# Performance work log

Hardware: AMD Instinct MI355X
Metric: run time of the kernel (lower is better)

Reference implementation:

```python
"""Hybrid autoregressive decoder layer with Hymba-style parallel head groups.

Per layer (pre-RMSNorm everywhere, one shared residual stream):
  h = h + 1/2 * SwiGLU_1(RMSNorm(h))                      (macaron half-step FFN)
  n = RMSNorm(h); u = n @ W_in                            (single combined input projection)
      columns of u are partitioned into two head groups:
        differential attention: 4 heads, q/k = 2 x 64 per head, v = 128 per head
        RWKV-7 time mixing:     8 heads of 64 (r, k, v) + decay / in-context-rate / gate LoRA inputs
  h = h + concat(diff_attn, rwkv7) @ W_out                (single output projection)
  h = h + 1/2 * SwiGLU_2(RMSNorm(h))                      (macaron half-step FFN)
16 learned meta tokens are prepended before the first layer and dropped at the end.

Inputs: x (BATCH, SEQ, D_MODEL) float32; meta_tokens (16, D_MODEL); all other
parameters carry a leading DEPTH axis.  Output: (BATCH, SEQ, D_MODEL).
"""
import math
import jax
import jax.numpy as jnp
from jax import lax

D_MODEL = 1024
BATCH = 2
SEQ = 8192
DEPTH = 1

N_META = 16
Q_BLOCK = 128
ROPE_THETA = 500000.0
NORM_EPS = 1e-6
DA_HEADS = 4
DA_QK_DIM = 64
DA_V_DIM = 2 * DA_QK_DIM
DA_WIDTH = DA_HEADS * DA_V_DIM
DA_QK_WIDTH = DA_HEADS * 2 * DA_QK_DIM
ROPE_DIM = DA_QK_DIM // 4
RW_HEAD = 64
RW_WIDTH = D_MODEL - DA_WIDTH
RW_HEADS = RW_WIDTH // RW_HEAD
D_DECAY_LORA = 64
D_AAA_LORA = 64
D_GATE_LORA = 160
GN_EPS = 64e-5
MIX_WIDTH = DA_WIDTH + RW_WIDTH
DA_IN = 2 * DA_QK_WIDTH + DA_WIDTH
RW_IN = 3 * RW_WIDTH + D_DECAY_LORA + D_AAA_LORA + D_GATE_LORA
N_IN = DA_IN + RW_IN
D_FF = 2816


def rms_norm(x, g, eps=NORM_EPS):
    xf = x.astype(jnp.float32)
    y = xf * lax.rsqrt(jnp.mean(xf * xf, axis=-1, keepdims=True) + eps)
    return (y * g.astype(jnp.float32)).astype(x.dtype)


def swiglu(x, w_gate, w_up, w_down):
    return (jax.nn.silu(x @ w_gate) * (x @ w_up)) @ w_down


def rope_tables(length):
    pos = jnp.arange(length, dtype=jnp.float32)
    inv_freq = ROPE_THETA ** (-jnp.arange(0, ROPE_DIM, 2, dtype=jnp.float32) / ROPE_DIM)
    ang = pos[:, None] * inv_freq[None, :]
    return jnp.cos(ang), jnp.sin(ang)


def apply_partial_rope(x, cos, sin):
    half = ROPE_DIM // 2
    c = cos[None, :, None, None, :].astype(x.dtype)
    s = sin[None, :, None, None, :].astype(x.dtype)
    x1, x2, rest = x[..., :half], x[..., half:ROPE_DIM], x[..., ROPE_DIM:]
    return jnp.concatenate([x1 * c - x2 * s, x2 * c + x1 * s, rest], axis=-1)


def token_shift(u, mix):
    prev = jnp.pad(u, ((0, 0), (1, 0), (0, 0)))[:, :-1]
    return u + (prev - u) * mix


def diff_attention(q, k, v, q_norm, k_norm, lq1, lk1, lq2, lk2, subln, cos, sin, lam_init):
    B, L, _ = q.shape
    q = q.reshape(B, L, DA_HEADS, 2, DA_QK_DIM)
    k = k.reshape(B, L, DA_HEADS, 2, DA_QK_DIM)
    v = v.reshape(B, L, DA_HEADS, DA_V_DIM)
    q = apply_partial_rope(rms_norm(q, q_norm), cos, sin)
    k = apply_partial_rope(rms_norm(k, k_norm), cos, sin)
    f32 = jnp.float32
    lam = (jnp.exp(jnp.sum(lq1.astype(f32) * lk1.astype(f32)))
           - jnp.exp(jnp.sum(lq2.astype(f32) * lk2.astype(f32))) + lam_init)
    kh = jnp.transpose(k, (0, 2, 3, 1, 4))
    vh = jnp.transpose(v, (0, 2, 1, 3))
    nb = L // Q_BLOCK
    qb = jnp.transpose(q, (0, 2, 3, 1, 4)).reshape(B, DA_HEADS, 2, nb, Q_BLOCK, DA_QK_DIM)
    qb = jnp.transpose(qb, (3, 0, 1, 2, 4, 5))
    kpos = jnp.arange(L)
    scale = DA_QK_DIM ** -0.5

    def one_block(args):
        q_blk, bi = args
        s = jnp.einsum('bhcqd,bhckd->bhcqk', q_blk, kh, preferred_element_type=f32) * scale
        qpos = bi * Q_BLOCK + jnp.arange(Q_BLOCK)
        s = jnp.where(kpos[None, :] <= qpos[:, None], s, -jnp.inf)
        p = jax.nn.softmax(s, axis=-1)
        attn = p[:, :, 0] - lam * p[:, :, 1]
        return jnp.einsum('bhqk,bhkd->bhqd', attn.astype(vh.dtype), vh)

    o = lax.map(one_block, (qb, jnp.arange(nb)))
    o = jnp.transpose(o, (1, 0, 3, 2, 4)).reshape(B, L, DA_HEADS, DA_V_DIM)
    o = rms_norm(o, subln) * (1.0 - lam_init)
    return o.reshape(B, L, DA_WIDTH)


def rwkv7_time_mix(r, k, v, w_lo, a_lo, g_lo, w0, w2, a0, a2, g2, k_k, k_a, r_k, ln_w, ln_b):
    B, L, C = r.shape
    f32 = jnp.float32

    def heads(t):
        return t.astype(f32).reshape(B, L, RW_HEADS, RW_HEAD)

    w_log = -jax.nn.softplus(-(w0 + jnp.tanh(w_lo) @ w2).astype(f32)) - 0.5
    decay = jnp.exp(-jnp.exp(w_log))
    a = jax.nn.sigmoid((a0 + a_lo @ a2).astype(f32))
    g = jax.nn.sigmoid(g_lo) @ g2
    kk = heads(k * k_k)
    kk = kk / jnp.maximum(jnp.linalg.norm(kk, axis=-1, keepdims=True), 1e-12)
    k = k.astype(f32) * (1.0 + (a - 1.0) * k_a.astype(f32))
    rh, kh, vh, wh, ah = heads(r), heads(k), heads(v), heads(decay), heads(a)
    a_neg = -kk
    b_vec = kk * ah

    def step(S, inp):
        r_t, w_t, k_t, v_t, an_t, b_t = inp
        sa = jnp.einsum('bhvk,bhk->bhv', S, an_t)
        S = S * w_t[:, :, None, :] + sa[..., None] * b_t[:, :, None, :] + v_t[..., None] * k_t[:, :, None, :]
        return S, jnp.einsum('bhvk,bhk->bhv', S, r_t)

    def seq_major(t):
        return jnp.swapaxes(t, 0, 1)

    S0 = jnp.zeros((B, RW_HEADS, RW_HEAD, RW_HEAD), f32)
    _, y = lax.scan(step, S0, (seq_major(rh), seq_major(wh), seq_major(kh),
                                seq_major(vh), seq_major(a_neg), seq_major(b_vec)))
    y = seq_major(y)
    mu = jnp.mean(y, axis=-1, keepdims=True)
    var = jnp.mean(jnp.square(y - mu), axis=-1, keepdims=True)
    y = ((y - mu) * lax.rsqrt(var + GN_EPS)).reshape(B, L, C) * ln_w.astype(f32) + ln_b.astype(f32)
    bonus = jnp.sum(rh * kh * r_k.astype(f32), axis=-1, keepdims=True) * vh
    out = (y + bonus.reshape(B, L, C)) * g.astype(f32)
    return out.astype(r.dtype)


def setup_inputs(seed: int = 0) -> dict:
    key = jax.random.key(seed)
    ks = jax.random.split(key, 32)
    f = jnp.float32

    def nrm(k, shape, scale):
        return jax.random.normal(k, shape, f) * scale

    def gain(k, shape):
        return 1.0 + 0.02 * jax.random.normal(k, shape, f)

    Dp = DEPTH
    ratio = jnp.arange(RW_WIDTH, dtype=f) / (RW_WIDTH - 1)
    w0_base = -7.0 + 5.0 * ratio ** 0.85 + 0.5
    return {
        "x": nrm(ks[0], (BATCH, SEQ, D_MODEL), 1.0),
        "meta_tokens": nrm(ks[1], (N_META, D_MODEL), 1.0),
        "ffn1_norm": gain(ks[2], (Dp, D_MODEL)),
        "ffn1_w_gate": nrm(ks[3], (Dp, D_MODEL, D_FF), D_MODEL ** -0.5),
        "ffn1_w_up": nrm(ks[4], (Dp, D_MODEL, D_FF), D_MODEL ** -0.5),
        "ffn1_w_down": nrm(ks[5], (Dp, D_FF, D_MODEL), D_FF ** -0.5),
        "mix_norm": gain(ks[6], (Dp, D_MODEL)),
        "w_in": nrm(ks[7], (Dp, D_MODEL, N_IN), D_MODEL ** -0.5),
        "da_q_norm": gain(ks[8], (Dp, DA_QK_DIM)),
        "da_k_norm": gain(ks[9], (Dp, DA_QK_DIM)),
        "da_lambda_q1": nrm(ks[10], (Dp, DA_QK_DIM), 0.1),
        "da_lambda_k1": nrm(ks[11], (Dp, DA_QK_DIM), 0.1),
        "da_lambda_q2": nrm(ks[12], (Dp, DA_QK_DIM), 0.1),
        "da_lambda_k2": nrm(ks[13], (Dp, DA_QK_DIM), 0.1),
        "da_subln": gain(ks[14], (Dp, DA_V_DIM)),
        "rw_shift_mix": jax.random.uniform(ks[15], (Dp, RW_IN), f),
        "rw_w0": w0_base[None, :] + nrm(ks[16], (Dp, RW_WIDTH), 0.1),
        "rw_w2": nrm(ks[17], (Dp, D_DECAY_LORA, RW_WIDTH), 0.1 * D_DECAY_LORA ** -0.5),
        "rw_a0": nrm(ks[18], (Dp, RW_WIDTH), 0.1),
        "rw_a2": nrm(ks[19], (Dp, D_AAA_LORA, RW_WIDTH), 0.1 * D_AAA_LORA ** -0.5),
        "rw_g2": nrm(ks[20], (Dp, D_GATE_LORA, RW_WIDTH), D_GATE_LORA ** -0.5),
        "rw_k_k": 0.85 + nrm(ks[21], (Dp, RW_WIDTH), 0.02),
        "rw_k_a": 1.0 + nrm(ks[22], (Dp, RW_WIDTH), 0.02),
        "rw_r_k": nrm(ks[23], (Dp, RW_HEADS, RW_HEAD), 0.1),
        "rw_ln_w": gain(ks[24], (Dp, RW_WIDTH)),
        "rw_ln_b": nrm(ks[25], (Dp, RW_WIDTH), 0.02),
        "w_out": nrm(ks[26], (Dp, MIX_WIDTH, D_MODEL), MIX_WIDTH ** -0.5),
        "ffn2_norm": gain(ks[27], (Dp, D_MODEL)),
        "ffn2_w_gate": nrm(ks[28], (Dp, D_MODEL, D_FF), D_MODEL ** -0.5),
        "ffn2_w_up": nrm(ks[29], (Dp, D_MODEL, D_FF), D_MODEL ** -0.5),
        "ffn2_w_down": nrm(ks[30], (Dp, D_FF, D_MODEL), D_FF ** -0.5),
    }


def reference(x, meta_tokens, ffn1_norm, ffn1_w_gate, ffn1_w_up, ffn1_w_down, mix_norm, w_in,
              da_q_norm, da_k_norm, da_lambda_q1, da_lambda_k1, da_lambda_q2, da_lambda_k2, da_subln,
              rw_shift_mix, rw_w0, rw_w2, rw_a0, rw_a2, rw_g2, rw_k_k, rw_k_a, rw_r_k, rw_ln_w, rw_ln_b,
              w_out, ffn2_norm, ffn2_w_gate, ffn2_w_up, ffn2_w_down):
    B, T, _ = x.shape
    L = N_META + T
    L_pad = -(-L // Q_BLOCK) * Q_BLOCK
    meta = jnp.broadcast_to(meta_tokens.astype(x.dtype)[None], (B, N_META, D_MODEL))
    h = jnp.concatenate([meta, x], axis=1)
    h = jnp.pad(h, ((0, 0), (0, L_pad - L), (0, 0)))
    cos, sin = rope_tables(L_pad)
    rw_splits = [RW_WIDTH, 2 * RW_WIDTH, 3 * RW_WIDTH,
                 3 * RW_WIDTH + D_DECAY_LORA, 3 * RW_WIDTH + D_DECAY_LORA + D_AAA_LORA]
    for l in range(DEPTH):
        lam_init = 0.8 - 0.6 * math.exp(-0.3 * l)
        h = h + 0.5 * swiglu(rms_norm(h, ffn1_norm[l]), ffn1_w_gate[l], ffn1_w_up[l], ffn1_w_down[l])
        n = rms_norm(h, mix_norm[l])
        u = n @ w_in[l]
        u_da, u_rw = u[..., :DA_IN], u[..., DA_IN:]
        q, k, v = jnp.split(u_da, [DA_QK_WIDTH, 2 * DA_QK_WIDTH], axis=-1)
        u_rw = token_shift(u_rw, rw_shift_mix[l])
        r_rw, k_rw, v_rw, w_lo, a_lo, g_lo = jnp.split(u_rw, rw_splits, axis=-1)
        o_da = diff_attention(q, k, v, da_q_norm[l], da_k_norm[l], da_lambda_q1[l], da_lambda_k1[l],
                              da_lambda_q2[l], da_lambda_k2[l], da_subln[l], cos, sin, lam_init)
        o_rw = rwkv7_time_mix(r_rw, k_rw, v_rw, w_lo, a_lo, g_lo, rw_w0[l], rw_w2[l], rw_a0[l],
                              rw_a2[l], rw_g2[l], rw_k_k[l], rw_k_a[l], rw_r_k[l], rw_ln_w[l], rw_ln_b[l])
        h = h + jnp.concatenate([o_da, o_rw], axis=-1) @ w_out[l]
        h = h + 0.5 * swiglu(rms_norm(h, ffn2_norm[l]), ffn2_w_gate[l], ffn2_w_up[l], ffn2_w_down[l])
    return h[:, N_META:L]
```

## Files before the change

kernel.hip:

```cpp
#include <hip/hip_runtime.h>
#include <hip/hip_cooperative_groups.h>
#include <cstdio>
#include <cstdint>
namespace cg = cooperative_groups;
namespace pg8 {
#define PG8_LAS __attribute__((address_space(3)))
typedef unsigned short bf16_t;
typedef short bf16x8 __attribute__((ext_vector_type(8)));
typedef float f32x4 __attribute__((ext_vector_type(4)));
typedef unsigned u32x4 __attribute__((ext_vector_type(4)));
constexpr int BM = 256, BK = 64, HALF = 128, HTB = HALF * BK * 2  , STAGE_BYTES = 8 * HTB, NXCD = 8, WGM = 8;

__host__ __device__ __forceinline__ int lds_byte(int r, int c) { const int st = (r >> 4) * 2 + (c >> 5), rr = r & 15, cc = c & 31, ob = rr * 64 + cc * 2; return st * 1024 + (ob ^ (((ob >> 9) & 1) << 5)); }
__host__ __device__ __forceinline__ void stage_rc(int b, int& R, int& C) { const int st = b / 1024, sb = b % 1024, swz = sb ^ (((sb >> 9) & 1) << 5); R = (st >> 1) * 16 + swz / 64; C = (st & 1) * 32 + (swz % 64) / 2; }
__host__ __device__ __forceinline__ int perm32(int rho) { const int n = rho >> 4, i = rho & 15; return 8 * (i >> 2) + 4 * n + (i & 3); }

struct Unit { int pm, pn; };
struct Gemm { const bf16_t* A; const bf16_t* Bt; int M, N, K; };

struct StaticOrder {
    int nM, nN, nwg, G, c;
    __host__ __device__ void init(int M, int N, int G_, int c_) { nM = M / BM; nN = N / BM; nwg = nM * nN; G = G_; c = c_; }
    __host__ __device__ bool next(int i, Unit& u) const {
        const long L = (long)i * G + c; if (L >= nwg) return false;
// ... 112 lines not shown
    if constexpr (!ALIGN_EPI) { if (wr == 0) PG8_BAR; }
    PG8_BAR;
    if constexpr (Epi::AFTER_DRAIN) { E.fused(acc, cur, wr, wc, fr, fq, lds, wid, lane); S.done(cur); }
#undef PG8_SA
#undef PG8_SB
#undef PG8_STAGE
#undef PG8_LDA
#undef PG8_LDB
#undef PG8_MMA
#undef PG8_WAIT_V
#undef PG8_WAIT_L
#undef PG8_BAR
#undef PG8_SCHED
}
}
#define PG8_SP2 true
#define PG8_ALIGN true
#define LAS __attribute__((address_space(3)))
typedef unsigned short bf16;
typedef short bf16x8 __attribute__((ext_vector_type(8)));
typedef short s16x4 __attribute__((ext_vector_type(4)));
typedef float f32x4 __attribute__((ext_vector_type(4)));
typedef float f32x2 __attribute__((ext_vector_type(2)));
typedef float f32x16 __attribute__((ext_vector_type(16)));
typedef unsigned u32x4 __attribute__((ext_vector_type(4)));
typedef unsigned u32x2 __attribute__((ext_vector_type(2)));

constexpr int NWAVES = 8, NTHR = 512;
constexpr int BATCH = 2, T = 8192, D = 1024, FF = 2816, NMETA = 16, LP = 8208, M = BATCH * T, PR = BATCH * LP;
constexpr int NIN = 3360, NINP = 3584, DAW = 1536, RWW = 1824, VP = 8256;
constexpr float NORM_EPS = 1e-6f, GN_EPS = 64e-5f;
constexpr size_t MiB = 1u << 20;
constexpr size_t WS_XB = 0, WS_T = 32 * MiB, WS_URW = 32 * MiB, WS_UDA = 90 * MiB, WS_Y = 90 * MiB;
constexpr size_t WS_Q = 139 * MiB, QKV_BYTES = (size_t)BATCH * 4 * VP * 128 * 2, WS_K = WS_Q + QKV_BYTES, WS_VT = WS_K + QKV_BYTES;
constexpr size_t WS_W1A = 139 * MiB, WS_W1D = 150 * MiB, WS_WIN = 156 * MiB, WS_XB2 = 106 * MiB  , WS_TC = 139 * MiB  , WS_W2A = 122 * MiB, WS_W2D = 133 * MiB;
constexpr size_t WS_E = 188 * MiB, WS_A = 205 * MiB, WS_G = 222 * MiB;
constexpr size_t WS_WOUT = 239 * MiB, WS_LORA = 241 * MiB, WS_SMALL = 242 * MiB, WS_END = 244 * MiB;
static_assert(WS_VT + QKV_BYTES <= WS_E && (size_t)PR * RWW * 2 <= (WS_UDA - WS_URW) && (size_t)PR * DAW * 2 <= (WS_Q - WS_UDA) && (size_t)PR * 512 * 2 <= 17 * MiB, "ws map");
static_assert(WS_TC + (size_t)(M / 2) * FF * 2 <= WS_E && WS_Y + (size_t)M * 512 * 2 <= WS_XB2 && WS_XB2 + (size_t)(M / 2) * D * 2 <= WS_W2A, "tail ws map");
constexpr size_t SM_SSQ0 = 0, SM_SSQ1 = 65536, SM_SSQ2 = 131072, SM_BETA = 196608  , SM_XBM = 786432, SM_XBM2 = 819200, SM_TM = 851968  , SM_SSQM0 = 950272, SM_SSQM1 = 950528, SM_MISC = 950784;
constexpr int SUBW = 3584;
constexpr size_t SM_BAR = 983040;

__device__ __forceinline__ unsigned f2bf(float f) { unsigned u = __builtin_bit_cast(unsigned, f); return (u + 0x7fffu + ((u >> 16) & 1u)) >> 16; }
typedef __bf16 bf16x2_t __attribute__((ext_vector_type(2)));
__device__ __forceinline__ unsigned pk2(float lo, float hi) { const f32x2 v = {lo, hi}; return __builtin_bit_cast(unsigned, __builtin_convertvector(v, bf16x2_t)); }
__device__ __forceinline__ float bf2f(unsigned short b) { return __builtin_bit_cast(float, (unsigned)b << 16); }
__device__ __forceinline__ float bflo(unsigned w) { return __builtin_bit_cast(float, w << 16); }
__device__ __forceinline__ float bfhi(unsigned w) { return __builtin_bit_cast(float, w & 0xffff0000u); }
__device__ __forceinline__ float wave_sum(float v) {
#pragma unroll
    for (int o = 1; o < 64; o <<= 1) v += __shfl_xor(v, o);
    return v;
}
__device__ __forceinline__ float sigmoidf_(float x) { return __builtin_amdgcn_rcpf(1.0f + __expf(-x)); }
__device__ __forceinline__ u32x4 pack8(const float* v) { u32x4 w; w.x = pk2(v[0], v[1]); w.y = pk2(v[2], v[3]); w.z = pk2(v[4], v[5]); w.w = pk2(v[6], v[7]); return w; }
__device__ __forceinline__ void unpack8(u32x4 w, float* v) { v[0] = bflo(w.x); v[1] = bfhi(w.x); v[2] = bflo(w.y); v[3] = bfhi(w.y); v[4] = bflo(w.z); v[5] = bfhi(w.z); v[6] = bflo(w.w); v[7] = bfhi(w.w); }

struct Args {
    const float* in[31];
    float* out; unsigned char* ws;
};
enum { I_X = 0, I_META, I_F1N, I_F1G, I_F1U, I_F1D, I_MIXN, I_WIN, I_QN, I_KN, I_LQ1, I_LK1, I_LQ2, I_LK2, I_SUBLN, I_SHIFT, I_W0, I_W2, I_A0, I_A2, I_G2, I_KK, I_KA, I_RK, I_LNW, I_LNB, I_WOUT,
       I_F2N, I_F2G, I_F2U, I_F2D };

__device__ __forceinline__ int amap_tile(int k, int half) { return (k < 16 ? k : k + 16) + 16 * half; }
__device__ __forceinline__ int cmap_tile(int pm, int half) { const int p = pm - 16 * half; return p < 16 ? p : p - 16; }
struct EpiSwiglu {
    static constexpr bool PERM = true, AFTER_DRAIN = false;
    bf16* Tout; const float* ssq; int half, mode;
    __device__ __forceinline__ void operator()(const pg8::f32x4 (&acc)[2][2][4][2], const pg8::Unit& u, int wr, int wc, int fr, int fq) const {
        const int tA = mode == 1 ? amap_tile(u.pm, half) : u.pm;
        const int row0 = u.pm * 256 + wr * 64 + fr, row0A = tA * 256 + wr * 64 + fr, hc0 = u.pn * 128 + wc * 32 + 8 * fq;
#pragma unroll
        for (int ai = 0; ai < 2; ++ai)
#pragma unroll
            for (int m = 0; m < 4; ++m) {
                const int row = row0 + ai * 128 + m * 16;
                const float rs = rsqrtf(ssq[row0A + ai * 128 + m * 16] * (1.0f / D) + NORM_EPS);
                float t[8];
#pragma unroll
                for (int n = 0; n < 2; ++n)
#pragma unroll
                    for (int e = 0; e < 4; ++e) { const float g = acc[ai][0][m][n][e] * rs, up = acc[ai][1][m][n][e] * rs; t[4 * n + e] = g * sigmoidf_(g) * up; }
                *(u32x4*)(Tout + (size_t)row * FF + hc0) = pack8(t);
            }
    }
};
struct EpiRes {
    static constexpr bool PERM = true, AFTER_DRAIN = false;
    const float* base; float* out; bf16* xb; float* ssq; float scale; int half, mode;
    __device__ __forceinline__ void operator()(const pg8::f32x4 (&acc)[2][2][4][2], const pg8::Unit& u, int wr, int wc, int fr, int fq) const {
        const int tA = mode == 2 ? amap_tile(u.pm, half) : u.pm, tC = mode == 1 ? cmap_tile(u.pm, half) : u.pm;
        const int row0 = tA * 256 + wr * 64 + fr, row0C = tC * 256 + wr * 64 + fr, col0 = u.pn * 256 + wc * 32 + 8 * fq;
#pragma unroll
        for (int ai = 0; ai < 2; ++ai)
#pragma unroll
            for (int m = 0; m < 4; ++m) {
                const int row = row0 + ai * 128 + m * 16, rowC = row0C + ai * 128 + m * 16; float s = 0.f;
#pragma unroll
                for (int bj = 0; bj < 2; ++bj) {
                    const size_t o = (size_t)row * D + col0 + bj * 128, oC = (size_t)rowC * D + col0 + bj * 128;
                    const f32x4 b0 = *(const f32x4*)(base + o), b1 = *(const f32x4*)(base + o + 4);
                    const f32x4 h0 = b0 + acc[ai][bj][m][0] * scale, h1 = b1 + acc[ai][bj][m][1] * scale;
                    *(f32x4*)(out + o) = h0; *(f32x4*)(out + o + 4) = h1;
                    if (xb) { u32x4 w; w.x = pk2(h0[0], h0[1]); w.y = pk2(h0[2], h0[3]); w.z = pk2(h1[0], h1[1]); w.w = pk2(h1[2], h1[3]); *(u32x4*)(xb + oC) = w; }
                    s += (h0[0] * h0[0] + h0[1] * h0[1]) + (h0[2] * h0[2] + h0[3] * h0[3]) + (h1[0] * h1[0] + h1[1] * h1[1]) + (h1[2] * h1[2] + h1[3] * h1[3]);
                }
                if (ssq) { s += __shfl_xor(s, 16); s += __shfl_xor(s, 32); if (fq == 0) atomicAdd(ssq + row, s); }
            }
    }
};
struct HalfOrder {
    pg8::StaticOrder so; int half, actual;
    __device__ __forceinline__ void init(int N, int G_, int c_, int half_, int actual_) { so.init(M / 2, N, G_, c_); half = half_; actual = actual_; }
    __device__ __forceinline__ bool next(int i, pg8::Unit& u) const { if (!so.next(i, u)) return false; if (actual) u.pm = amap_tile(u.pm, half); return true; }
    __device__ __forceinline__ void a_ready(const pg8::Unit&) const {}
    __device__ __forceinline__ void done(const pg8::Unit&) const {}
};
struct EpiU {
    static constexpr bool PERM = true, AFTER_DRAIN = false;
    bf16* uda; bf16* urw; const float* ssq;
    __device__ __forceinline__ void operator()(const pg8::f32x4 (&acc)[2][2][4][2], const pg8::Unit& u, int wr, int wc, int fr, int fq) const {
        const int row0 = u.pm * 256 + wr * 64 + fr, col0 = u.pn * 256 + wc * 32 + 8 * fq;
#pragma unroll
        for (int ai = 0; ai < 2; ++ai)
#pragma unroll
            for (int m = 0; m < 4; ++m) {
                const int row = row0 + ai * 128 + m * 16;
                const int pr = (row >> 13) * LP + NMETA + (row & 8191);
                const float rs = rsqrtf(ssq[row] * (1.0f / D) + NORM_EPS);
#pragma unroll
                for (int bj = 0; bj < 2; ++bj) {
                    const int c = col0 + bj * 128;
                    if (c < NIN) {
                        float t[8];
#pragma unroll
                        for (int n = 0; n < 2; ++n)
#pragma unroll
                            for (int e = 0; e < 4; ++e) t[4 * n + e] = acc[ai][bj][m][n][e] * rs;
                        bf16* dst = (c < DAW) ? (uda + (size_t)pr * DAW + c) : (urw + (size_t)pr * RWW + (c - DAW));
                        *(u32x4*)dst = pack8(t);
                    }
                }
            }
    }
};

// ... 98 lines not shown
    __syncthreads();
    if (threadIdx.x == 0) {
        unsigned* bar = b.bar;
        __builtin_amdgcn_s_waitcnt(0);
        unsigned nloc = b.st[0], nx = b.st[1];
        if (nloc == 0u) { xcd_barrier_complete(bar, b.x, nloc, nx, gsz ? gsz : gridDim.x); b.st[0] = nloc; b.st[1] = nx; }
        const unsigned old = xb_add(&bar[XB_XSUB(b.x)], 1u);
        const unsigned gen = old / nloc;
        if (old + 1u == (gen + 1u) * nloc) {
            __builtin_amdgcn_fence(__ATOMIC_RELEASE, "agent");
            asm volatile("s_waitcnt vmcnt(0)" ::: "memory");
            const unsigned og = xb_add(&bar[XB_TOP], 1u);
            const unsigned tg = og / nx;
            if (og + 1u == (tg + 1u) * nx) xb_add(&bar[XB_TOPGEN], 1u);
            else XB_SPIN(xb_ld(&bar[XB_TOPGEN]) == tg, bar);
            __builtin_amdgcn_fence(__ATOMIC_ACQUIRE, "agent");
            xb_add(&bar[XB_XGEN(b.x)], 1u);
            asm volatile("s_waitcnt vmcnt(0)" ::: "memory");
        } else {
            XB_SPIN(xb_ld(&bar[XB_XGEN(b.x)]) == gen, bar);
            __builtin_amdgcn_fence(__ATOMIC_ACQUIRE, "agent");
            asm volatile("s_waitcnt vmcnt(0)" ::: "memory");
        }
    }
    __syncthreads();
}

__device__ __forceinline__ void p6_half(const bf16* URW, const bf16* Ab, const bf16* Gb, const bf16* Y, bf16* XB, const float* mixp, const float* ka, const float* rk, const float* lnwp, const float* lnbp,
                                        int half, int wi, int nw, int lane) {
    const int c0 = 8 * lane;
    float mr[8], mk[8], mv[8], kac[8], rkc[8], lnw[8], lnb[8];
#pragma unroll
    for (int j = 0; j < 8; ++j) { mr[j] = mixp[c0 + j]; mk[j] = mixp[512 + c0 + j]; mv[j] = mixp[1024 + c0 + j]; kac[j] = ka[c0 + j]; rkc[j] = rk[c0 + j]; lnw[j] = lnwp[c0 + j]; lnb[j] = lnbp[c0 + j]; }
    for (int r = wi; r < M / 2; r += nw) {
        const int m = amap_tile(r >> 8, half) * 256 + (r & 255);
        const int b = m >> 13, t = m & 8191, pr = b * LP + NMETA + t;
        const bf16* cur = URW + (size_t)pr * RWW + c0; const bf16* prv = cur - RWW;
        float rc[8], rp[8], kc[8], kp[8], vc[8], vp[8], a8[8], g8[8], y[8];
        unpack8(*(const u32x4*)cur, rc); unpack8(*(const u32x4*)prv, rp); unpack8(*(const u32x4*)(cur + 512), kc); unpack8(*(const u32x4*)(prv + 512), kp);
        unpack8(*(const u32x4*)(cur + 1024), vc); unpack8(*(const u32x4*)(prv + 1024), vp);
        unpack8(*(const u32x4*)(Ab + (size_t)pr * 512 + c0), a8); unpack8(*(const u32x4*)(Gb + (size_t)pr * 512 + c0), g8);
        unpack8(*(const u32x4*)(Y + (size_t)m * 512 + c0), y);
        float s = 0.f, beta = 0.f;
#pragma unroll
        for (int j = 0; j < 8; ++j) { s += y[j]; const float r_ = rc[j] + (rp[j] - rc[j]) * mr[j], k_ = kc[j] + (kp[j] - kc[j]) * mk[j]; beta += r_ * (k_ * (1.0f + (a8[j] - 1.0f) * kac[j])) * rkc[j]; }
        s += __shfl_xor(s, 1); s += __shfl_xor(s, 2); s += __shfl_xor(s, 4);
        beta += __shfl_xor(beta, 1); beta += __shfl_xor(beta, 2); beta += __shfl_xor(beta, 4);
        const float mu = s * (1.0f / 64); float q = 0.f;
#pragma unroll
        for (int j = 0; j < 8; ++j) { y[j] -= mu; q += y[j] * y[j]; }
        q += __shfl_xor(q, 1); q += __shfl_xor(q, 2); q += __shfl_xor(q, 4);
        const float rstd = rsqrtf(q * (1.0f / 64) + GN_EPS);
        float o[8];
#pragma unroll
        for (int j = 0; j < 8; ++j) { const float v_ = vc[j] + (vp[j] - vc[j]) * mv[j]; o[j] = (y[j] * rstd * lnw[j] + lnb[j] + beta * v_) * g8[j]; }
        *(u32x4*)(XB + (size_t)m * D + 512 + c0) = pack8(o);
    }
}
#define TAIL_HALF(HALF_, GS_, CI_, BAR1_, BAR2_, BAR3_) do { \
        p6_half(URW, Ab, Gb, Y, XB, args.in[I_SHIFT], args.in[I_KA], args.in[I_RK], args.in[I_LNW], args.in[I_LNB], (HALF_), (CI_) * NWAVES + wave, (GS_) * NWAVES, lane); \
        BAR1_; \
        { pg8::Gemm g{XB, WOUT, M / 2, D, D}; HalfOrder S; S.init(D, (GS_), (CI_), (HALF_), 1); EpiRes E{out, out, XB2, ssq2, 1.0f, (HALF_), 1}; \
          pg8::gemm_phase<EpiRes, HalfOrder, PG8_ALIGN, PG8_SP2>(lds, g, S, E); } \
        BAR2_; \
        { pg8::Gemm g{XB2, W2A, M / 2, 2 * FF, D}; HalfOrder S; S.init(2 * FF, (GS_), (CI_), (HALF_), 0); EpiSwiglu E{TC, ssq2, (HALF_), 1}; \
          pg8::gemm_phase<EpiSwiglu, HalfOrder, PG8_ALIGN, PG8_SP2>(lds, g, S, E); } \
        BAR3_; \
        { pg8::Gemm g{TC, W2D, M / 2, D, FF}; HalfOrder S; S.init(D, (GS_), (CI_), (HALF_), 0); EpiRes E{out, out, nullptr, nullptr, 0.5f, (HALF_), 2}; \
          pg8::gemm_phase<EpiRes, HalfOrder, PG8_ALIGN, PG8_SP2>(lds, g, S, E); } \
    } while (0)
__device__ __forceinline__ void sub_barrier(unsigned* ctr, unsigned target) {
    asm volatile("s_waitcnt vmcnt(0)" ::: "memory");
    __syncthreads();
    if (threadIdx.x == 0) {
        __builtin_amdgcn_fence(__ATOMIC_RELEASE, "agent"); asm volatile("s_waitcnt vmcnt(0)" ::: "memory");
        __hip_atomic_fetch_add(ctr, 1u, __ATOMIC_RELAXED, __HIP_MEMORY_SCOPE_AGENT);
        unsigned sp = 0;
        while (__hip_atomic_load(ctr, __ATOMIC_RELAXED, __HIP_MEMORY_SCOPE_AGENT) < target) { __builtin_amdgcn_s_sleep(2); if (++sp > (1u << 22)) break; }
        __builtin_amdgcn_fence(__ATOMIC_ACQUIRE, "agent"); asm volatile("s_waitcnt vmcnt(0)" ::: "memory");
    }
    __syncthreads();
}
__device__ __forceinline__ void wait_flag(unsigned* ctr, unsigned target) {
    if (threadIdx.x == 0) {
        unsigned sp = 0;
        while (__hip_atomic_load(ctr, __ATOMIC_RELAXED, __HIP_MEMORY_SCOPE_AGENT) < target) { __builtin_amdgcn_s_sleep(4); if (++sp > (1u << 22)) break; }
        __builtin_amdgcn_fence(__ATOMIC_ACQUIRE, "agent"); asm volatile("s_waitcnt vmcnt(0)" ::: "memory");
    }
    __syncthreads();
}
constexpr int LDS_BYTES = 147456;
constexpr int ATT_KB = 64 * 272, ATT_VB = 128 * 136, ATT_BUF = ATT_KB + ATT_VB;
constexpr int LDS_MISC = 143360;
constexpr int SCAN_STEP_F = 384, SCAN_CH = 32;

__global__ void __launch_bounds__(NTHR, 2) fwd_kernel(Args args) {
    extern __shared__ __attribute__((aligned(16))) unsigned char lds_raw[];
    LAS unsigned char* lds = (LAS unsigned char*)lds_raw;
    const int tid = threadIdx.x, lane = tid & 63, wave = __builtin_amdgcn_readfirstlane(tid >> 6);
    const int G = gridDim.x, bx = blockIdx.x;
    const int gw = bx * NWAVES + wave, NGW = G * NWAVES;
    unsigned char* ws = args.ws;
// ... 195 lines not shown
#pragma unroll
                    for (int j = 0; j < 8; ++j) { float v = c8[j] + (p8[j] - c8[j]) * mixp[col + j];
                        if (s < 2) v = tanhf(v); else if (s >= 4) v = sigmoidf_(v);
                        c8[j] = v; }
                    const u32x4 w = pack8(c8); const bf16x8 f = __builtin_bit_cast(bf16x8, w);
                    if (s < 2) Aw[s] = f; else if (s < 4) Aa[s - 2] = f; else Ag[s - 4] = f;
                }
                for (int cb = cb0; cb < cb0 + 16; ++cb) {
                    const int n = cb * 16 + r16;
                    f32x4 aw = {0.f, 0.f, 0.f, 0.f}, aa = aw, ag = aw;
#pragma unroll
                    for (int s = 0; s < 2; ++s) { aw = mfma16(Aw[s], *(const bf16x8*)(W2T + n * 64 + 32 * s + 8 * q4), aw); aa = mfma16(Aa[s], *(const bf16x8*)(A2T + n * 64 + 32 * s + 8 * q4), aa); }
#pragma unroll
                    for (int s = 0; s < 5; ++s) ag = mfma16(Ag[s], *(const bf16x8*)(G2T + n * 160 + 32 * s + 8 * q4), ag);
                    const float w0 = args.in[I_W0][n], a0 = args.in[I_A0][n];
#pragma unroll
                    for (int e = 0; e < 4; ++e) {
                        const size_t o = (size_t)(rg * 16 + 4 * q4 + e) * 512 + n;
                        Eb[o] = (bf16)f2bf(0.6065306597126334f * sigmoidf_(w0 + aw[e]));
                        Ab[o] = (bf16)f2bf(sigmoidf_(a0 + aa[e]));
                        Gb[o] = (bf16)f2bf(ag[e]);
                    }
                }
            }
        }
    }
    xcd_barrier(xbar);

    {
        if (bx < 64) {
            const int chain = bx >> 2, quarter = bx & 3, b = chain >> 3, h = chain & 7;
            constexpr int SC2 = 16, OPF = 320, NC2 = LP / SC2;
            static_assert(NC2 * SC2 == LP && (NC2 & 1) == 1, "chunking");
            LAS float* OP = (LAS float*)lds;
            LAS unsigned short* RB = (LAS unsigned short*)(lds + 40960);
            LAS unsigned char* SP = lds + 45056;
            if (wave >= 4) {
                const int lw = wave - 4, li = lane >> 4, lq = lane & 15, c4 = h * 64 + 4 * lq;
                const float* mixp = args.in[I_SHIFT];
                const f32x4 mix_r = *(const f32x4*)(mixp + c4), mix_k = *(const f32x4*)(mixp + 512 + c4), mix_v = *(const f32x4*)(mixp + 1024 + c4);
                const f32x4 kkc = *(const f32x4*)(args.in[I_KK] + c4), kac = *(const f32x4*)(args.in[I_KA] + c4);
                struct LSet { u32x2 rc, rp, kc, kp, vc, vp, e, a; float iv; };
                LSet s0, s1;
                const bf16* ubase = URW + (size_t)b * LP * RWW + c4; const bf16* ebase = Eb + (size_t)b * LP * 512 + c4; const bf16* abase = Ab + (size_t)b * LP * 512 + c4; const float* ibase = INV + (size_t)b * LP * 8 + h;
                bf16* ybase = Y + (size_t)b * T * 512 + h * 64 + 16 * quarter + 4 * (lane >> 4);
                unsigned* halfflag = (unsigned*)(sm + SM_BAR) + SUBW + 64 * 7;
#define UNPK4_(w_) ((f32x4){bflo((w_).x), bfhi((w_).x), bflo((w_).y), bfhi((w_).y)})
#define SCAN_LOAD(S_, c_) do { const int p_ = (c_) * SC2 + 4 * lw + li; const int pm_ = p_ > 0 ? p_ - 1 : 0; const bf16* u_ = ubase + (size_t)p_ * RWW; const bf16* um_ = ubase + (size_t)pm_ * RWW; \
        S_.rc = *(const u32x2*)u_; S_.kc = *(const u32x2*)(u_ + 512); S_.vc = *(const u32x2*)(u_ + 1024); S_.rp = *(const u32x2*)um_; S_.kp = *(const u32x2*)(um_ + 512); S_.vp = *(const u32x2*)(um_ + 1024); \
        S_.e = *(const u32x2*)(ebase + (size_t)p_ * 512); S_.a = *(const u32x2*)(abase + (size_t)p_ * 512); S_.iv = ibase[(size_t)p_ * 8]; } while (0)
#define SCAN_PROC(S_, c_) do { const int p_ = (c_) * SC2 + 4 * lw + li; const float pz_ = p_ == 0 ? 0.f : 1.f;     \
        const f32x4 rc_ = UNPK4_(S_.rc), kc_ = UNPK4_(S_.kc), vc_ = UNPK4_(S_.vc), rp_ = UNPK4_(S_.rp) * pz_, kq_ = UNPK4_(S_.kp) * pz_, vp_ = UNPK4_(S_.vp) * pz_, e_ = UNPK4_(S_.e), a_ = UNPK4_(S_.a); \
        const f32x4 r_ = rc_ + (rp_ - rc_) * mix_r, k_ = kc_ + (kq_ - kc_) * mix_k, v_ = vc_ + (vp_ - vc_) * mix_v; \
        const f32x4 kk_ = k_ * kkc * S_.iv, kpv_ = k_ * ((a_ - 1.0f) * kac + 1.0f); \
        const f32x4 w_ = {__expf(-e_.x), __expf(-e_.y), __expf(-e_.z), __expf(-e_.w)}; \
        LAS float* dst_ = OP + ((c_) & 1) * (SC2 * OPF) + (4 * lw + li) * OPF + 4 * lq; \
        *(LAS f32x4*)dst_ = w_; *(LAS f32x4*)(dst_ + 64) = -kk_; *(LAS f32x4*)(dst_ + 128) = kk_ * a_; *(LAS f32x4*)(dst_ + 192) = kpv_; *(LAS f32x4*)(dst_ + 256) = v_; \
        *(LAS u32x2*)(RB + ((c_) & 1) * (SC2 * 64) + (4 * lw + li) * 64 + 4 * lq) = (u32x2){pk2(r_.x, r_.y), pk2(r_.z, r_.w)}; } while (0)
#define SCAN_YPASS(c_) do { _Pragma("unroll") for (int i_ = 0; i_ < 4; ++i_) { const int st_ = 4 * lw + i_, p_ = (c_) * SC2 + st_; \
        const LAS unsigned char* sp_ = SP + ((c_) & 1) * 36864 + (st_ * 16 + (lane & 15)) * 144 + 16 * (lane >> 4); const LAS unsigned short* rb_ = RB + ((c_) & 1) * (SC2 * 64) + st_ * 64 + 8 * (lane >> 4); \
        f32x4 acc_ = {0.f, 0.f, 0.f, 0.f}; \
        acc_ = mfma16(*(const LAS bf16x8*)sp_, *(const LAS bf16x8*)rb_, acc_); acc_ = mfma16(*(const LAS bf16x8*)(sp_ + 64), *(const LAS bf16x8*)(rb_ + 32), acc_); \
        if ((lane & 15) == 0 && p_ >= NMETA) *(u32x2*)(ybase + (size_t)(p_ - NMETA) * 512) = (u32x2){pk2(acc_.x, acc_.y), pk2(acc_.z, acc_.w)}; } } while (0)
                SCAN_LOAD(s0, 0); SCAN_LOAD(s1, 1); SCAN_PROC(s0, 0); SCAN_LOAD(s0, 2);
                __syncthreads();
                for (int c = 0; c < NC2; c += 2) {
                    if (c == 258 && wave == 4 && lane == 0) {
                        __builtin_amdgcn_fence(__ATOMIC_RELEASE, "agent"); asm volatile("s_waitcnt vmcnt(0)" ::: "memory");
                        __hip_atomic_fetch_add(halfflag, 1u, __ATOMIC_RELAXED, __HIP_MEMORY_SCOPE_AGENT);
                    }
                    if (c >= 1) SCAN_YPASS(c - 1);
                    if (c + 1 < NC2) { SCAN_PROC(s1, c + 1); if (c + 3 < NC2) SCAN_LOAD(s1, c + 3); }
                    __syncthreads();
                    if (c + 1 < NC2) {
                        SCAN_YPASS(c);
                        if (c == 256) asm volatile("s_waitcnt vmcnt(0)" ::: "memory");
                        if (c + 2 < NC2) { SCAN_PROC(s0, c + 2); if (c + 4 < NC2) SCAN_LOAD(s0, c + 4); }
                        __syncthreads();
                    }
                }
                SCAN_YPASS(NC2 - 1);
#undef SCAN_LOAD
#undef UNPK4_
#undef SCAN_PROC
#undef SCAN_YPASS
            } else {
                const int rr = lane >> 4, kq = lane & 15, vrow = 16 * quarter + 4 * wave + rr;
                f32x4 S = {0.f, 0.f, 0.f, 0.f};
                __builtin_amdgcn_s_setprio(3);
                __syncthreads();
                for (int c = 0; c < NC2; ++c) {
                    const LAS float* cb = OP + (c & 1) * (SC2 * OPF);
                    LAS unsigned char* spw = SP + (c & 1) * 36864 + (4 * wave + rr) * 144 + 8 * kq;
                    f32x4 w = ((const LAS f32x4*)cb)[kq], an = ((const LAS f32x4*)(cb + 64))[kq], bv = ((const LAS f32x4*)(cb + 128))[kq], kp = ((const LAS f32x4*)(cb + 192))[kq];
                    float vv = cb[256 + vrow];
#define SB_ __builtin_amdgcn_sched_barrier(0)
#pragma unroll
                    for (int st = 0; st < SC2; ++st) {
                        const bool more = st + 1 < SC2;
                        const LAS float* sp = cb + (more ? st + 1 : st) * OPF;
                        f32x4 nw = w, nan_ = an, nbv = bv, nkp = kp; float nvv = vv;
                        f32x2 t = S.zw * an.zw; SB_;
                        t = S.xy * an.xy + t; SB_;
                        f32x2 u01 = kp.xy * vv; SB_;
                        float x = t.x + t.y; SB_;
                        f32x2 u23 = kp.zw * vv; SB_;
                        u01 = S.xy * w.xy + u01; SB_;
                        x += dpp_f(x, 0); SB_;
                        u23 = S.zw * w.zw + u23; SB_;
                        if (more) nw = ((const LAS f32x4*)sp)[kq]; SB_;
                        x += dpp_f(x, 1); SB_;
                        if (more) nan_ = ((const LAS f32x4*)(sp + 64))[kq]; SB_;
                        if (more) nbv = ((const LAS f32x4*)(sp + 128))[kq]; SB_;
                        x += dpp_f(x, 2); SB_;
                        if (more) nkp = ((const LAS f32x4*)(sp + 192))[kq]; SB_;
                        if (more) nvv = sp[256 + vrow]; SB_;
                        x += dpp_f(x, 3); SB_;
                        S.xy = bv.xy * x + u01; SB_;
                        S.zw = bv.zw * x + u23; SB_;
                        *(LAS u32x2*)(spw + st * 2304) = (u32x2){pk2(S.x, S.y), pk2(S.z, S.w)}; SB_;
                        w = nw; an = nan_; bv = nbv; kp = nkp; vv = nvv;
                    }
#undef SB_
                    __syncthreads();
                }
                __builtin_amdgcn_s_setprio(0);
            }
            __syncthreads();
        }
        if (bx >= 64) {
            const float lam = misc[0];
            LAS unsigned* shu = (LAS unsigned*)(lds + LDS_MISC);
            const int c = wave >> 2, qg = wave & 3, r32 = lane & 31, hh = lane >> 5;
            for (;;) {
                if (tid == 0) shu[0] = atomicAdd(qctr, 1u);
                __syncthreads();
                const unsigned un = shu[0];
                if (un >= 512u) break;
                const int qi = (un < 256u) ? 31 - (int)(un >> 3) : 63 - (int)((un - 256u) >> 3), bh = (int)(un & 7u), b = bh >> 2, h = bh & 3;
                const int qbase = NMETA + 128 * qi + 32 * qg, qpos = qbase + r32;
                const bf16* qrow = Qb + ((size_t)bh * VP + qpos) * 128 + c * 64 + 8 * hh;
                bf16x8 qf[4];
#pragma unroll
                for (int s = 0; s < 4; ++s) qf[s] = *(const bf16x8*)(qrow + 16 * s);
                f32x16 o[4];
#pragma unroll
                for (int d = 0; d < 4; ++d)
#pragma unroll
                    for (int e = 0; e < 16; ++e) o[d][e] = 0.f;
                float mrun = -1e30f, lsum = 0.f;
                const int ntiles = 2 * qi + 3;
                const bf16* ksrc[2]; const bf16* vsrc[2]; int kdst[2], vdst[2];
#pragma unroll
                for (int ii = 0; ii < 2; ++ii) { const int id = tid + NTHR * ii;
                    ksrc[ii] = Kb + ((size_t)bh * VP + (id >> 4)) * 128 + (id & 15) * 8; kdst[ii] = (id >> 4) * 272 + (id & 15) * 16;
                    vsrc[ii] = Vt + ((size_t)bh * 128 + (id >> 3)) * VP + (id & 7) * 8; vdst[ii] = ATT_KB + (id >> 3) * 136 + (id & 7) * 16; }
                u32x4 kr[2], vr[2];
#define ATT_LOAD(j_) do { _Pragma("unroll") for (int ii = 0; ii < 2; ++ii) { kr[ii] = *(const u32x4*)(ksrc[ii] + (size_t)(j_) * 64 * 128); vr[ii] = *(const u32x4*)(vsrc[ii] + (j_) * 64); } } while (0)
#define ATT_WRITE(j_) do { LAS unsigned char* bb_ = lds + ((j_) & 1) * ATT_BUF; _Pragma("unroll") for (int ii = 0; ii < 2; ++ii) { *(LAS u32x4*)(bb_ + kdst[ii]) = kr[ii]; \
        *(LAS u32x2*)(bb_ + vdst[ii]) = (u32x2){vr[ii].x, vr[ii].y}; *(LAS u32x2*)(bb_ + vdst[ii] + 8) = (u32x2){vr[ii].z, vr[ii].w}; } } while (0)
                ATT_LOAD(0); ATT_WRITE(0);
                __syncthreads();
                for (int j = 0; j < ntiles; ++j) {
                    if (j + 1 < ntiles) ATT_LOAD(j + 1);
                    if (64 * j <= qbase + 31) {
                        const LAS unsigned char* kb_ = lds + (j & 1) * ATT_BUF + r32 * 272 + c * 128 + hh * 16;
                        const LAS unsigned char* vb_ = lds + (j & 1) * ATT_BUF + ATT_KB + r32 * 136 + hh * 8;
                        f32x16 s0, s1;
#pragma unroll
                        for (int e = 0; e < 16; ++e) { s0[e] = 0.f; s1[e] = 0.f; }
#pragma unroll
                        for (int s = 0; s < 4; ++s) { s0 = mfma32(*(const LAS bf16x8*)(kb_ + s * 32), qf[s], s0); s1 = mfma32(*(const LAS bf16x8*)(kb_ + 32 * 272 + s * 32), qf[s], s1); }
// ... 49 lines not shown
#pragma unroll
                    for (int d = 0; d < 4; ++d)
#pragma unroll
                        for (int e = 0; e < 16; ++e) { const float v = o[d][e] * inv - lam * X[((qg * 4 + d) * 16 + e) * 64 + lane]; o[d][e] = v; sq += v * v; }
                    sq += __shfl_xor(sq, 32);
                    const float rn = rsqrtf(sq * (1.0f / 128) + NORM_EPS) * 0.8f;
                    bf16* orow = XB + (size_t)(b * T + 128 * qi + 32 * qg + r32) * D + h * 128;
#pragma unroll
                    for (int d = 0; d < 4; ++d)
#pragma unroll
                        for (int g4 = 0; g4 < 4; ++g4) {
                            const int dv0 = 32 * d + 8 * g4 + 4 * hh;
                            const f32x4 sl = *(const f32x4*)(args.in[I_SUBLN] + dv0);
                            u32x2 w; w.x = pk2(o[d][4 * g4] * rn * sl.x, o[d][4 * g4 + 1] * rn * sl.y); w.y = pk2(o[d][4 * g4 + 2] * rn * sl.z, o[d][4 * g4 + 3] * rn * sl.w);
                            *(u32x2*)(orow + dv0) = w;
                        }
                }
                __syncthreads();
            }
        }
        if (bx >= 64) {
            LAS float* scr = (LAS float*)(lds + wave * 16640);
            constexpr int IT_G = (D / 64) * (FF / 64), IT_D = (FF / 64) * (D / 64), NIT = 2 * IT_G + IT_D;
            for (int it = (bx - 64) * NWAVES + wave; it < NIT; it += (G - 64) * NWAVES) {
                int r = it;
                if (r < IT_G) { transpose_item(args.in[I_F2G], D, FF, W2A, args.in[I_F2N], 1, scr, r, lane); continue; } r -= IT_G;
                if (r < IT_G) { transpose_item(args.in[I_F2U], D, FF, W2A, args.in[I_F2N], 2, scr, r, lane); continue; } r -= IT_G;
                transpose_item(args.in[I_F2D], FF, D, W2D, nullptr, 0, scr, r, lane);
            }
            unsigned* subw = (unsigned*)(sm + SM_BAR) + SUBW;
            XcdBarrier xsub; xsub.bar = (unsigned*)(sm + SM_BAR) + 4096; xsub.x = xbar.x; xsub.st = (volatile LAS unsigned*)(lds + LDS_MISC + 72); const unsigned GS = (unsigned)(G - 64);
            xcd_barrier(xsub, GS);
            wait_flag(subw + 64 * 7, 64u);
            TAIL_HALF(0, G - 64, bx - 64, xcd_barrier(xsub, GS), xcd_barrier(xsub, GS), xcd_barrier(xsub, GS));
        }
    }
    xcd_barrier(xbar);

    TAIL_HALF(1, G, bx, xcd_barrier(xbar), xcd_barrier(xbar), xcd_barrier(xbar));
}

extern "C" void kernel_launch(void* const* d_in, const int* in_sizes, int n_in, void* d_out, int out_size, void* d_ws, size_t ws_size, hipStream_t stream) {
    static int grid = 0;
    if (grid == 0) {
        if (n_in != 31 || out_size != M * D || ws_size < WS_END) { fprintf(stderr, "kernel_launch: unexpected shapes (n_in %d out %d ws %zu)\n", n_in, out_size, ws_size); grid = -1; return; }
        int dev = 0, cus = 0, per_cu = 0;
        (void)hipGetDevice(&dev); (void)hipDeviceGetAttribute(&cus, hipDeviceAttributeMultiprocessorCount, dev);
        if (hipFuncSetAttribute((const void*)fwd_kernel, hipFuncAttributeMaxDynamicSharedMemorySize, LDS_BYTES) != hipSuccess) { fprintf(stderr, "kernel_launch: hipFuncSetAttribute failed\n"); grid = -1; return; }
        if (hipOccupancyMaxActiveBlocksPerMultiprocessor(&per_cu, (const void*)fwd_kernel, NTHR, LDS_BYTES) != hipSuccess || per_cu < 1) { fprintf(stderr, "kernel_launch: occupancy query says %d\n", per_cu); per_cu = 1; }
        (void)hipGetLastError();
        grid = cus;
        if (grid > cus * per_cu) grid = cus * per_cu;
        if (grid > 256) grid = 256;
    }
    if (grid < 0) return;
    Args a{};
    for (int i = 0; i < 31; ++i) a.in[i] = (const float*)d_in[i];
    a.out = (float*)d_out; a.ws = (unsigned char*)d_ws;
    (void)hipMemsetAsync((unsigned char*)d_ws + WS_SMALL + SM_BAR, 0, 32768, stream);
    void* kargs[] = {&a};
    hipError_t e = hipLaunchCooperativeKernel((const void*)fwd_kernel, dim3(grid), dim3(NTHR), kargs, LDS_BYTES, stream);
    if (e != hipSuccess) fprintf(stderr, "cooperative launch failed: %s (grid %d)\n", hipGetErrorString(e), grid);
}
```

Measured before the change: 1.518 ms.

## Split tail halves unevenly and merge both FFN2 down-projections into one full GEMM

Changes the row split between the two tail halves from 16/16 to 21/11 tiles per batch, so that the first half, which overlaps with attention on a subset of blocks, covers more rows. The workspace layout, tile maps, scan flag chunk and attention work order are updated to match. The FFN2 down-projection is removed from each half and run once as a single GEMM over all rows on the full grid after a barrier. This is meant to balance the overlapped work and avoid running a small, underfilled down-projection twice, at the cost of an extra grid barrier and a larger TC buffer.

```diff
diff --git a/kernel.hip b/kernel.hip
--- a/kernel.hip
+++ b/kernel.hip
@@ -168,12 +168,13 @@
 constexpr float NORM_EPS = 1e-6f, GN_EPS = 64e-5f;
 constexpr size_t MiB = 1u << 20;
 constexpr size_t WS_XB = 0, WS_T = 32 * MiB, WS_URW = 32 * MiB, WS_UDA = 90 * MiB, WS_Y = 90 * MiB;
-constexpr size_t WS_Q = 139 * MiB, QKV_BYTES = (size_t)BATCH * 4 * VP * 128 * 2, WS_K = WS_Q + QKV_BYTES, WS_VT = WS_K + QKV_BYTES;
-constexpr size_t WS_W1A = 139 * MiB, WS_W1D = 150 * MiB, WS_WIN = 156 * MiB, WS_XB2 = 106 * MiB  , WS_TC = 139 * MiB  , WS_W2A = 122 * MiB, WS_W2D = 133 * MiB;
-constexpr size_t WS_E = 188 * MiB, WS_A = 205 * MiB, WS_G = 222 * MiB;
-constexpr size_t WS_WOUT = 239 * MiB, WS_LORA = 241 * MiB, WS_SMALL = 242 * MiB, WS_END = 244 * MiB;
-static_assert(WS_VT + QKV_BYTES <= WS_E && (size_t)PR * RWW * 2 <= (WS_UDA - WS_URW) && (size_t)PR * DAW * 2 <= (WS_Q - WS_UDA) && (size_t)PR * 512 * 2 <= 17 * MiB, "ws map");
-static_assert(WS_TC + (size_t)(M / 2) * FF * 2 <= WS_E && WS_Y + (size_t)M * 512 * 2 <= WS_XB2 && WS_XB2 + (size_t)(M / 2) * D * 2 <= WS_W2A, "tail ws map");
+constexpr int NT0 = 21, NT1 = 32 - NT0;
+constexpr size_t WS_Q = 287 * MiB / 2, QKV_BYTES = (size_t)BATCH * 4 * VP * 128 * 2, WS_K = WS_Q + QKV_BYTES, WS_VT = WS_K + QKV_BYTES;
+constexpr size_t WS_W1A = 139 * MiB, WS_W1D = 150 * MiB, WS_WIN = 156 * MiB, WS_XB2 = 106 * MiB  , WS_TC = 287 * MiB / 2  , WS_W2A = 127 * MiB, WS_W2D = 138 * MiB;
+constexpr size_t WS_E = 403 * MiB / 2, WS_A = 871 * MiB / 4, WS_G = 234 * MiB;
+constexpr size_t WS_WOUT = 1001 * MiB / 4, WS_LORA = 505 * MiB / 2, WS_SMALL = 253 * MiB, WS_END = 255 * MiB;
+static_assert(WS_VT + QKV_BYTES <= WS_E && (size_t)PR * RWW * 2 <= (WS_UDA - WS_URW) && (size_t)PR * DAW * 2 <= (WS_Q - WS_UDA) && WS_E + (size_t)PR * 512 * 2 <= WS_A && WS_A + (size_t)PR * 512 * 2 <= WS_G && WS_G + (size_t)PR * 512 * 2 <= WS_WOUT, "ws map");
+static_assert(WS_TC + (size_t)M * FF * 2 <= WS_WOUT && WS_TC + (size_t)(2 * NT0 * 256) * FF * 2 <= WS_E && WS_Y + (size_t)M * 512 * 2 <= WS_XB2 && WS_XB2 + (size_t)(2 * NT0 * 256) * D * 2 <= WS_W2A && WS_W2A + (size_t)2 * FF * D * 2 <= WS_W2D && WS_W2D + (size_t)FF * D * 2 <= WS_Q, "tail ws map");
 constexpr size_t SM_SSQ0 = 0, SM_SSQ1 = 65536, SM_SSQ2 = 131072, SM_BETA = 196608  , SM_XBM = 786432, SM_XBM2 = 819200, SM_TM = 851968  , SM_SSQM0 = 950272, SM_SSQM1 = 950528, SM_MISC = 950784;
 constexpr int SUBW = 3584;
 constexpr size_t SM_BAR = 983040;
@@ -200,8 +201,8 @@
 enum { I_X = 0, I_META, I_F1N, I_F1G, I_F1U, I_F1D, I_MIXN, I_WIN, I_QN, I_KN, I_LQ1, I_LK1, I_LQ2, I_LK2, I_SUBLN, I_SHIFT, I_W0, I_W2, I_A0, I_A2, I_G2, I_KK, I_KA, I_RK, I_LNW, I_LNB, I_WOUT,
        I_F2N, I_F2G, I_F2U, I_F2D };
 
-__device__ __forceinline__ int amap_tile(int k, int half) { return (k < 16 ? k : k + 16) + 16 * half; }
-__device__ __forceinline__ int cmap_tile(int pm, int half) { const int p = pm - 16 * half; return p < 16 ? p : p - 16; }
+__device__ __forceinline__ int amap_tile(int k, int half) { const int n = half ? NT1 : NT0, base = half ? NT0 : 0; return k < n ? base + k : 32 + base + (k - n); }
+__device__ __forceinline__ int cmap_tile(int pm, int half) { const int n = half ? NT1 : NT0, base = half ? NT0 : 0; return pm < 32 ? pm - base : n + (pm - 32 - base); }
 struct EpiSwiglu {
     static constexpr bool PERM = true, AFTER_DRAIN = false;
     bf16* Tout; const float* ssq; int half, mode;
@@ -227,7 +228,7 @@
     static constexpr bool PERM = true, AFTER_DRAIN = false;
     const float* base; float* out; bf16* xb; float* ssq; float scale; int half, mode;
     __device__ __forceinline__ void operator()(const pg8::f32x4 (&acc)[2][2][4][2], const pg8::Unit& u, int wr, int wc, int fr, int fq) const {
-        const int tA = mode == 2 ? amap_tile(u.pm, half) : u.pm, tC = mode == 1 ? cmap_tile(u.pm, half) : u.pm;
+        const int tA = mode == 2 ? amap_tile(u.pm, half) : (mode == 3 ? (u.pm < 2 * NT0 ? amap_tile(u.pm, 0) : amap_tile(u.pm - 2 * NT0, 1)) : u.pm), tC = mode == 1 ? cmap_tile(u.pm, half) : u.pm;
         const int row0 = tA * 256 + wr * 64 + fr, row0C = tC * 256 + wr * 64 + fr, col0 = u.pn * 256 + wc * 32 + 8 * fq;
 #pragma unroll
         for (int ai = 0; ai < 2; ++ai)
@@ -249,7 +250,7 @@
 };
 struct HalfOrder {
     pg8::StaticOrder so; int half, actual;
-    __device__ __forceinline__ void init(int N, int G_, int c_, int half_, int actual_) { so.init(M / 2, N, G_, c_); half = half_; actual = actual_; }
+    __device__ __forceinline__ void init(int N, int G_, int c_, int half_, int actual_) { so.init((half_ ? 2 * NT1 : 2 * NT0) * 256, N, G_, c_); half = half_; actual = actual_; }
     __device__ __forceinline__ bool next(int i, pg8::Unit& u) const { if (!so.next(i, u)) return false; if (actual) u.pm = amap_tile(u.pm, half); return true; }
     __device__ __forceinline__ void a_ready(const pg8::Unit&) const {}
     __device__ __forceinline__ void done(const pg8::Unit&) const {}
@@ -414,7 +415,7 @@
     float mr[8], mk[8], mv[8], kac[8], rkc[8], lnw[8], lnb[8];
 #pragma unroll
     for (int j = 0; j < 8; ++j) { mr[j] = mixp[c0 + j]; mk[j] = mixp[512 + c0 + j]; mv[j] = mixp[1024 + c0 + j]; kac[j] = ka[c0 + j]; rkc[j] = rk[c0 + j]; lnw[j] = lnwp[c0 + j]; lnb[j] = lnbp[c0 + j]; }
-    for (int r = wi; r < M / 2; r += nw) {
+    for (int r = wi; r < (half ? 2 * NT1 : 2 * NT0) * 256; r += nw) {
         const int m = amap_tile(r >> 8, half) * 256 + (r & 255);
         const int b = m >> 13, t = m & 8191, pr = b * LP + NMETA + t;
         const bf16* cur = URW + (size_t)pr * RWW + c0; const bf16* prv = cur - RWW;
@@ -439,17 +440,14 @@
         *(u32x4*)(XB + (size_t)m * D + 512 + c0) = pack8(o);
     }
 }
-#define TAIL_HALF(HALF_, GS_, CI_, BAR1_, BAR2_, BAR3_) do { \
+#define TAIL_HALF(HALF_, GS_, CI_, BAR1_, BAR2_) do { \
         p6_half(URW, Ab, Gb, Y, XB, args.in[I_SHIFT], args.in[I_KA], args.in[I_RK], args.in[I_LNW], args.in[I_LNB], (HALF_), (CI_) * NWAVES + wave, (GS_) * NWAVES, lane); \
         BAR1_; \
         { pg8::Gemm g{XB, WOUT, M / 2, D, D}; HalfOrder S; S.init(D, (GS_), (CI_), (HALF_), 1); EpiRes E{out, out, XB2, ssq2, 1.0f, (HALF_), 1}; \
           pg8::gemm_phase<EpiRes, HalfOrder, PG8_ALIGN, PG8_SP2>(lds, g, S, E); } \
         BAR2_; \
-        { pg8::Gemm g{XB2, W2A, M / 2, 2 * FF, D}; HalfOrder S; S.init(2 * FF, (GS_), (CI_), (HALF_), 0); EpiSwiglu E{TC, ssq2, (HALF_), 1}; \
+        { pg8::Gemm g{XB2, W2A, M / 2, 2 * FF, D}; HalfOrder S; S.init(2 * FF, (GS_), (CI_), (HALF_), 0); EpiSwiglu E{TC + (size_t)((HALF_) ? 2 * NT0 * 256 : 0) * FF, ssq2, (HALF_), 1}; \
           pg8::gemm_phase<EpiSwiglu, HalfOrder, PG8_ALIGN, PG8_SP2>(lds, g, S, E); } \
-        BAR3_; \
-        { pg8::Gemm g{TC, W2D, M / 2, D, FF}; HalfOrder S; S.init(D, (GS_), (CI_), (HALF_), 0); EpiRes E{out, out, nullptr, nullptr, 0.5f, (HALF_), 2}; \
-          pg8::gemm_phase<EpiRes, HalfOrder, PG8_ALIGN, PG8_SP2>(lds, g, S, E); } \
     } while (0)
 __device__ __forceinline__ void sub_barrier(unsigned* ctr, unsigned target) {
     asm volatile("s_waitcnt vmcnt(0)" ::: "memory");
@@ -711,6 +709,8 @@
             const int chain = bx >> 2, quarter = bx & 3, b = chain >> 3, h = chain & 7;
             constexpr int SC2 = 16, OPF = 320, NC2 = LP / SC2;
             static_assert(NC2 * SC2 == LP && (NC2 & 1) == 1, "chunking");
+            constexpr int CF = (NMETA + NT0 * 256) / SC2 - 1;
+            static_assert((CF & 1) == 0 && (NMETA + NT0 * 256) % SC2 == 0, "flag chunk must be handled in the second half of a loop iteration");
             LAS float* OP = (LAS float*)lds;
             LAS unsigned short* RB = (LAS unsigned short*)(lds + 40960);
             LAS unsigned char* SP = lds + 45056;
@@ -744,7 +744,7 @@
                 SCAN_LOAD(s0, 0); SCAN_LOAD(s1, 1); SCAN_PROC(s0, 0); SCAN_LOAD(s0, 2);
                 __syncthreads();
                 for (int c = 0; c < NC2; c += 2) {
-                    if (c == 258 && wave == 4 && lane == 0) {
+                    if (c == CF + 2 && wave == 4 && lane == 0) {
                         __builtin_amdgcn_fence(__ATOMIC_RELEASE, "agent"); asm volatile("s_waitcnt vmcnt(0)" ::: "memory");
                         __hip_atomic_fetch_add(halfflag, 1u, __ATOMIC_RELAXED, __HIP_MEMORY_SCOPE_AGENT);
                     }
@@ -753,7 +753,7 @@
                     __syncthreads();
                     if (c + 1 < NC2) {
                         SCAN_YPASS(c);
-                        if (c == 256) asm volatile("s_waitcnt vmcnt(0)" ::: "memory");
+                        if (c == CF) asm volatile("s_waitcnt vmcnt(0)" ::: "memory");
                         if (c + 2 < NC2) { SCAN_PROC(s0, c + 2); if (c + 4 < NC2) SCAN_LOAD(s0, c + 4); }
                         __syncthreads();
                     }
@@ -816,7 +816,7 @@
                 __syncthreads();
                 const unsigned un = shu[0];
                 if (un >= 512u) break;
-                const int qi = (un < 256u) ? 31 - (int)(un >> 3) : 63 - (int)((un - 256u) >> 3), bh = (int)(un & 7u), b = bh >> 2, h = bh & 3;
+                const int qi = (un < 16u * NT0) ? (2 * NT0 - 1) - (int)(un >> 3) : 63 - (int)((un - 16u * NT0) >> 3), bh = (int)(un & 7u), b = bh >> 2, h = bh & 3;
                 const int qbase = NMETA + 128 * qi + 32 * qg, qpos = qbase + r32;
                 const bf16* qrow = Qb + ((size_t)bh * VP + qpos) * 128 + c * 64 + 8 * hh;
                 bf16x8 qf[4];
@@ -932,12 +932,18 @@
             XcdBarrier xsub; xsub.bar = (unsigned*)(sm + SM_BAR) + 4096; xsub.x = xbar.x; xsub.st = (volatile LAS unsigned*)(lds + LDS_MISC + 72); const unsigned GS = (unsigned)(G - 64);
             xcd_barrier(xsub, GS);
             wait_flag(subw + 64 * 7, 64u);
-            TAIL_HALF(0, G - 64, bx - 64, xcd_barrier(xsub, GS), xcd_barrier(xsub, GS), xcd_barrier(xsub, GS));
+            TAIL_HALF(0, G - 64, bx - 64, xcd_barrier(xsub, GS), xcd_barrier(xsub, GS));
         }
     }
     xcd_barrier(xbar);
 
-    TAIL_HALF(1, G, bx, xcd_barrier(xbar), xcd_barrier(xbar), xcd_barrier(xbar));
+    TAIL_HALF(1, G, bx, xcd_barrier(xbar), xcd_barrier(xbar));
+    xcd_barrier(xbar);
+    {
+        pg8::Gemm g{TC, W2D, M, D, FF}; pg8::StaticOrder S; S.init(M, D, G, bx);
+        EpiRes E{out, out, nullptr, nullptr, 0.5f, 0, 3};
+        pg8::gemm_phase<EpiRes, pg8::StaticOrder, PG8_ALIGN, PG8_SP2>(lds, g, S, E);
+    }
 }
 
 extern "C" void kernel_launch(void* const* d_in, const int* in_sizes, int n_in, void* d_out, int out_size, void* d_ws, size_t ws_size, hipStream_t stream) {
```

Result: no change. 1.507 ms (-0.7%).
